# Kernel optimization log

Measured on AMD Instinct MI355X. Metric: run time of the kernel, lower is better.

The kernel has to match this reference:

```python
import math
import jax, jax.numpy as jnp
from jax import lax

D_MODEL = 1024
BATCH = 8
SEQ = 2048
DEPTH = 2
DEC_BATCH = 128
DEC_SEQ = 1
PAST_LEN = 16384

N_EVEN = (DEPTH + 1) // 2
N_ODD = DEPTH // 2
RMS_EPS = 1e-6
NORM_EPS = 1e-5

RET_HEADS = 4
RET_DK = D_MODEL // RET_HEADS // 2
RET_DV = D_MODEL // RET_HEADS
RET_QK_WIDTH = RET_HEADS * RET_DK
RET_V_WIDTH = RET_HEADS * RET_DV
RET_CHUNK = 128
ROPE_BASE = 10000.0

S5_GROUP = 16
S5_WIDTH = D_MODEL
S5_GROUPS = S5_WIDTH // S5_GROUP
S5_STATE = 64
S5_DT_MIN = 1e-3
S5_DT_MAX = 1e-1

HG_HEAD_DIM = 128
HG_WIDTH = D_MODEL
HG_HEADS = HG_WIDTH // HG_HEAD_DIM
HG_CHUNK = 64

MIX0_WIDTH = RET_V_WIDTH + S5_WIDTH
IN0_WIDTH = 2 * RET_QK_WIDTH + 2 * RET_V_WIDTH + 2 * S5_WIDTH
SPLIT0 = (RET_QK_WIDTH, 2 * RET_QK_WIDTH, 2 * RET_QK_WIDTH + RET_V_WIDTH,
          2 * RET_QK_WIDTH + 2 * RET_V_WIDTH, 2 * RET_QK_WIDTH + 2 * RET_V_WIDTH + S5_WIDTH)
IN1_WIDTH = 4 * HG_WIDTH


def rms_norm(x, w):
    x32 = x.astype(jnp.float32)
    y = x32 * lax.rsqrt(jnp.mean(x32 * x32, axis=-1, keepdims=True) + RMS_EPS)
    return y.astype(x.dtype) * w


def head_group_norm(o, w):
    mu = jnp.mean(o, axis=-1, keepdims=True)
    c = o - mu
    y = c * lax.rsqrt(jnp.mean(c * c, axis=-1, keepdims=True) + NORM_EPS)
    return y.reshape(o.shape[0], o.shape[1], -1) * w.astype(jnp.float32)


def head_rms_norm(o, w):
    y = o * lax.rsqrt(jnp.mean(o * o, axis=-1, keepdims=True) + RMS_EPS)
    return y.reshape(o.shape[0], o.shape[1], -1) * w.astype(jnp.float32)


def rotary(x, pos):
    half = x.shape[-1] // 2
    inv = ROPE_BASE ** (-jnp.arange(half, dtype=jnp.float32) / half)
    ang = pos.astype(jnp.float32)[:, None] * inv[None, :]
    cos = jnp.cos(ang)[None, :, None, :]
    sin = jnp.sin(ang)[None, :, None, :]
    x1, x2 = x[..., :half], x[..., half:]
    return jnp.concatenate([x1 * cos - x2 * sin, x1 * sin + x2 * cos], axis=-1)


def retention(q, k, v, s0):
    bsz, t, nh, _ = q.shape
    dv = v.shape[-1]
    blk = math.gcd(t, RET_CHUNK)
    nblk = t // blk
    log_gamma = jnp.log1p(-jnp.exp2(-5.0 - jnp.arange(nh, dtype=jnp.float32)))
    idx = jnp.arange(blk, dtype=jnp.float32)
    diff = idx[:, None] - idx[None, :]
    decay_mask = jnp.where(diff >= 0, jnp.exp(log_gamma[:, None, None] * jnp.maximum(diff, 0.0)), 0.0)
    q_decay = jnp.exp(log_gamma[:, None] * (idx + 1.0))[:, :, None]
    k_decay = jnp.exp(log_gamma[:, None] * (blk - 1.0 - idx))[:, :, None]
    blk_decay = jnp.exp(log_gamma * blk)[:, None, None]

    def to_blocks(a):
        return a.reshape(bsz, nblk, blk, nh, a.shape[-1]).transpose(1, 0, 3, 2, 4)

    def step(s, inp):
        qb, kb, vb = inp
        scores = jnp.einsum('bhld,bhmd->bhlm', qb, kb) * decay_mask
        o = (jnp.einsum('bhlm,bhme->bhle', scores, vb)
             + jnp.einsum('bhld,bhde->bhle', qb * q_decay, s))
        s = blk_decay * s + jnp.einsum('bhld,bhle->bhde', kb * k_decay, vb)
        return s, o

    s, o = lax.scan(step, s0, (to_blocks(q), to_blocks(k), to_blocks(v)))
    o = o.transpose(1, 0, 3, 2, 4).reshape(bsz, t, nh, dv)
    return o, s


def s5_scan(u, lam_re, lam_im, log_dt, b_re, b_im, c_re, c_im, d_skip, s0_re, s0_im):
    bsz, t, w = u.shape
    f32 = jnp.float32
    lam_re = lam_re.astype(f32); lam_im = lam_im.astype(f32)
    b_re = b_re.astype(f32); b_im = b_im.astype(f32)
    c_re = c_re.astype(f32); c_im = c_im.astype(f32)
    ug = u.reshape(bsz, t, S5_GROUPS, S5_GROUP).transpose(1, 0, 2, 3)
    dt = jnp.exp(log_dt.astype(f32))[:, None]
    mag = jnp.exp(lam_re * dt)
    ang = lam_im * dt
    lb_re = mag * jnp.cos(ang)
    lb_im = mag * jnp.sin(ang)
    nr = lb_re - 1.0
    den = lam_re * lam_re + lam_im * lam_im
    fac_re = (nr * lam_re + lb_im * lam_im) / den
    fac_im = (lb_im * lam_re - nr * lam_im) / den
    bb_re = fac_re[..., None] * b_re - fac_im[..., None] * b_im
    bb_im = fac_re[..., None] * b_im + fac_im[..., None] * b_re
    x_re = jnp.einsum('tbgc,gpc->tbgp', ug, bb_re)
    x_im = jnp.einsum('tbgc,gpc->tbgp', ug, bb_im)
    s0_re = s0_re.astype(f32); s0_im = s0_im.astype(f32)
    x_re = x_re.at[0].add(lb_re * s0_re - lb_im * s0_im)
    x_im = x_im.at[0].add(lb_re * s0_im + lb_im * s0_re)
    a_re = jnp.broadcast_to(lb_re, (t, 1, S5_GROUPS, S5_STATE))
    a_im = jnp.broadcast_to(lb_im, (t, 1, S5_GROUPS, S5_STATE))

    def combine(e1, e2):
        a1r, a1i, b1r, b1i = e1
        a2r, a2i, b2r, b2i = e2
        return (a2r * a1r - a2i * a1i, a2r * a1i + a2i * a1r,
                a2r * b1r - a2i * b1i + b2r, a2r * b1i + a2i * b1r + b2i)

    _, _, h_re, h_im = lax.associative_scan(combine, (a_re, a_im, x_re, x_im), axis=0)
    y = jnp.einsum('tbgp,gcp->tbgc', h_re, c_re) - jnp.einsum('tbgp,gcp->tbgc', h_im, c_im)
    y = y.transpose(1, 0, 2, 3).reshape(bsz, t, w) + d_skip.astype(f32) * u
    return y, h_re[-1], h_im[-1]


def hgrn2_chunkwise(q, log_f, k, i, s0):
    bsz, t, nh, dk = q.shape
    blk = math.gcd(t, HG_CHUNK)
    nblk = t // blk
    causal = jnp.tril(jnp.ones((blk, blk), dtype=bool))[:, :, None]

    def to_blocks(a):
        return a.reshape(bsz, nblk, blk, nh, a.shape[-1]).transpose(1, 0, 3, 2, 4)

    def step(s, inp):
        qb, fb, kb, ib = inp
        cum = jnp.cumsum(fb, axis=2)
        rel = cum[:, :, :, None, :] - cum[:, :, None, :, :]
        wdec = jnp.exp(jnp.where(causal, rel, -jnp.inf))
        att = jnp.einsum('bhld,bhlmd,bhmd->bhlm', qb, wdec, kb)
        o = (jnp.einsum('bhlm,bhme->bhle', att, ib)
             + jnp.einsum('bhld,bhde->bhle', qb * jnp.exp(cum), s))
        last = cum[:, :, -1:, :]
        s = (jnp.exp(last[:, :, 0, :])[..., None] * s
             + jnp.einsum('bhld,bhle->bhde', kb * jnp.exp(last - cum), ib))
        return s, o

    s, o = lax.scan(step, s0, (to_blocks(q), to_blocks(log_f), to_blocks(k), to_blocks(i)))
    o = o.transpose(1, 0, 3, 2, 4).reshape(bsz, t, nh, dk)
    return o, s


def hgrn_lower_bound(p, layer):
    sm = jax.nn.softmax(p.astype(jnp.float32), axis=0)
    return (jnp.cumsum(sm, axis=0) - sm[0])[layer]


def even_mixer(h, pos, s_ret, s5_re0, s5_im0, w_in, gn_w, lam_re, lam_im, log_dt,
               b_re, b_im, c_re, c_im, d_skip, glu_w, glu_b, w_out):
    bsz, t, _ = h.shape
    f32 = jnp.float32
    z = h @ w_in
    q, k, v, g_a, u, g_b = jnp.split(z, SPLIT0, axis=-1)
    q = rotary(q.astype(f32).reshape(bsz, t, RET_HEADS, RET_DK), pos)
    k = rotary(k.astype(f32).reshape(bsz, t, RET_HEADS, RET_DK), pos) * (RET_DK ** -0.5)
    v = v.astype(f32).reshape(bsz, t, RET_HEADS, RET_DV)
    o_ret, s_ret_new = retention(q, k, v, s_ret.astype(f32))
    a_out = head_group_norm(o_ret, gn_w).astype(h.dtype) * jax.nn.silu(g_a)
    y5, s5_re_new, s5_im_new = s5_scan(u.astype(f32), lam_re, lam_im, log_dt, b_re, b_im,
                                       c_re, c_im, d_skip, s5_re0, s5_im0)
    y5 = jax.nn.gelu(y5).astype(h.dtype)
    y5 = y5 * jax.nn.sigmoid(y5 @ glu_w + glu_b)
    b_out = y5 * jax.nn.silu(g_b)
    out = jnp.concatenate([a_out, b_out], axis=-1) @ w_out
    return out, s_ret_new, s5_re_new, s5_im_new


def odd_mixer(h, s_hg, lower_bound, w_in, norm_w, w_out):
    bsz, t, _ = h.shape
    f32 = jnp.float32
    z = h @ w_in
    q, f_raw, i, g = jnp.split(z, 4, axis=-1)
    q = jax.nn.silu(q.astype(f32))
    f_gate = lower_bound + (1.0 - lower_bound) * jax.nn.sigmoid(f_raw.astype(f32))
    log_f = jnp.log(f_gate)
    k = 1.0 - f_gate
    shp = (bsz, t, HG_HEADS, HG_HEAD_DIM)
    o, s_new = hgrn2_chunkwise(q.reshape(shp), log_f.reshape(shp), k.reshape(shp),
                               i.astype(f32).reshape(shp), s_hg.astype(f32))
    o = head_rms_norm(o, norm_w).astype(h.dtype) * jax.nn.silu(g)
    return o @ w_out, s_new


def trunk(x, pos, ret_s, s5r_s, s5i_s, hg_s, weights):
    (norm_w, final_norm_w, w_in0, ret_gn_w, s5_lam_re, s5_lam_im, s5_log_dt, s5_b_re, s5_b_im,
     s5_c_re, s5_c_im, s5_d, s5_glu_w, s5_glu_b, w_out0, w_in1, hg_lower_bounds, hg_norm_w, w_out1) = weights
    new_ret, new_s5r, new_s5i, new_hg = [], [], [], []
    for layer in range(DEPTH):
        h = rms_norm(x, norm_w[layer])
        if layer % 2 == 0:
            e = layer // 2
            mix, sr, s5r, s5i = even_mixer(h, pos, ret_s[e], s5r_s[e], s5i_s[e], w_in0[e], ret_gn_w[e],
                                           s5_lam_re[e], s5_lam_im[e], s5_log_dt[e], s5_b_re[e], s5_b_im[e],
                                           s5_c_re[e], s5_c_im[e], s5_d[e], s5_glu_w[e], s5_glu_b[e], w_out0[e])
            new_ret.append(sr.astype(x.dtype))
            new_s5r.append(s5r.astype(x.dtype))
            new_s5i.append(s5i.astype(x.dtype))
        else:
            o_idx = layer // 2
            lb = hgrn_lower_bound(hg_lower_bounds, layer)
            mix, sh = odd_mixer(h, hg_s[o_idx], lb, w_in1[o_idx], hg_norm_w[o_idx], w_out1[o_idx])
            new_hg.append(sh.astype(x.dtype))
        x = x + mix
    y = rms_norm(x, final_norm_w)
    return y, jnp.stack(new_ret), jnp.stack(new_s5r), jnp.stack(new_s5i), jnp.stack(new_hg)


def setup_inputs(seed: int = 0) -> dict:
    key = jax.random.key(seed)
    ks = jax.random.split(key, 32)
    f32 = jnp.float32

    def nrm(k, shape, scale):
        return jax.random.normal(k, shape, f32) * scale

    n_idx = jnp.arange(S5_STATE, dtype=f32)
    return {
# ... rest of the reference not shown
```

## Files before the change

### kernel.hip

```cpp
#include <hip/hip_runtime.h>
#include <hip/hip_cooperative_groups.h>
#include <cstdio>
namespace cg = cooperative_groups;

#ifndef PH_MAX
#define PH_MAX 13
#endif
#ifndef COOP
#define COOP 1
#endif

typedef unsigned short bf16_t;
typedef short bf16x8 __attribute__((ext_vector_type(8)));
typedef float f32x4 __attribute__((ext_vector_type(4)));
typedef unsigned u32x4 __attribute__((ext_vector_type(4)));
typedef unsigned u32x2 __attribute__((ext_vector_type(2)));
#define LAS __attribute__((address_space(3)))
#define DEVI __device__ __forceinline__

constexpr int TT = 2048, NBP = 8, MP = 16384, MS = 128, DM = 1024;
constexpr size_t MiB = (size_t)1 << 20;
constexpr size_t O_YP = 0, O_YS = 16777216, O_RETP = 16908288, O_RETS = 17956864, O_S5RP = 34734080, O_S5IP = 34766848,
                 O_S5RS = 34799616, O_S5IS = 35323904, O_HGP = 35848192, O_HGS = 36896768;
constexpr size_t WS_WIN0T = 0, WS_BT1 = 10 * MiB, WS_KT = 18 * MiB, WS_WGLUT = 34 * MiB, WS_WOUT0T = 36 * MiB, WS_WIN1T = 40 * MiB,
// ... 578 lines not shown
            if (k < 256) { const int s = k >> 4, cp = k & 15; v[j] = t >= s ? kg[(t - s) * 256 + c * 16 + cp] : 0.f; }
            else { const int q = k - 256, pp = q & 63; const float a = pwr[(t + 1) * 64 + pp], b = pwi[(t + 1) * 64 + pp];
                v[j] = q < 64 ? (cr[c * 64 + pp] * a - ci[c * 64 + pp] * b) : -(cr[c * 64 + pp] * b + ci[c * 64 + pp] * a); }
        }
        u32x4 o; o.x = pack2(v[0], v[1]); o.y = pack2(v[2], v[3]); o.z = pack2(v[4], v[5]); o.w = pack2(v[6], v[7]);
        *(u32x4*)(bt2 + (size_t)n * 384 + k8) = o;
    }
    bf16_t* bt1 = (bf16_t*)(ws + WS_BT1) + (size_t)g * 256 * 256;
    for (int i = tid; i < 256 * 32; i += 512) {
        const int n = i >> 5, k8 = (i & 31) * 8;
        float v[8];
#pragma unroll
        for (int j = 0; j < 8; ++j) {
            const int k = k8 + j, s = k >> 4, cp = k & 15;
            if (n >= 128) v[j] = 0.f;
            else { const int pp = n & 63; const float a = pwr[(15 - s) * 64 + pp], b = pwi[(15 - s) * 64 + pp], xr = bbr[pp * 16 + cp], xi = bbi[pp * 16 + cp];
                v[j] = n < 64 ? (a * xr - b * xi) : (a * xi + b * xr); }
        }
        u32x4 o; o.x = pack2(v[0], v[1]); o.y = pack2(v[2], v[3]); o.z = pack2(v[4], v[5]); o.w = pack2(v[6], v[7]);
        *(u32x4*)(bt1 + (size_t)n * 256 + k8) = o;
    }
}

DEVI void phase_prep(const int TIDX, const int BIDX, float* L, const Params& p) {
    const int tid = TIDX, bid = BIDX, G = gridDim.x, lane = tid & 63, wid = tid >> 6;
    char* ws = p.ws;
    for (int g = G - 1 - bid; g < 64; g += G) if (g >= 0) prep_s5_tables(TIDX, BIDX, L, p, g);
    __syncthreads();
    const int GT = G > 64 ? G - 64 : G;
    const int tb = (G > 64 && bid >= GT) ? (1 << 28) : bid;
    int jobbase = 0;
    prep_transpose(TIDX, BIDX, L, p.win0, 1024, 5120, (bf16_t*)(ws + WS_WIN0T), nullptr, true, tb, jobbase, GT);
    prep_transpose(TIDX, BIDX, L, p.gluw, 1024, 1024, (bf16_t*)(ws + WS_WGLUT), nullptr, false, tb, jobbase, GT);
    prep_transpose(TIDX, BIDX, L, p.wout0, 2048, 1024, (bf16_t*)(ws + WS_WOUT0T), nullptr, false, tb, jobbase, GT);
    prep_transpose(TIDX, BIDX, L, p.win1, 1024, 4096, (bf16_t*)(ws + WS_WIN1T), p.normw + 1024, false, tb, jobbase, GT);
    prep_transpose(TIDX, BIDX, L, p.wout1, 1024, 1024, (bf16_t*)(ws + WS_WOUT1T), nullptr, false, tb, jobbase, GT);
    bf16_t* h0 = (bf16_t*)(p.out + O_RETS); bf16_t* h0s = (bf16_t*)(ws + WS_H0S);
    for (int row = bid * 8 + wid; row < MP + 256; row += G * 8) {
        bf16_t* d = row < MP ? h0 + (size_t)row * 1024 : h0s + (size_t)(row - MP) * 1024;
        if (row >= MP + MS) { for (int i = 0; i < 4; ++i) *(u32x2*)(d + i * 256 + lane * 4) = (u32x2){0u, 0u}; continue; }
        const float* x = row < MP ? p.xp + (size_t)row * 1024 : p.xs + (size_t)(row - MP) * 1024;
        f32x4 v[4]; float s = 0.f;
#pragma unroll
        for (int i = 0; i < 4; ++i) { v[i] = *(const f32x4*)(x + i * 256 + lane * 4); s += v[i][0] * v[i][0] + v[i][1] * v[i][1] + v[i][2] * v[i][2] + v[i][3] * v[i][3]; }
        s = wave_sum(s);
        const float r = rsqrtf(s * (1.0f / 1024.0f) + 1e-6f);
#pragma unroll
        for (int i = 0; i < 4; ++i) { const f32x4 w = *(const f32x4*)(p.normw + i * 256 + lane * 4); *(u32x2*)(d + i * 256 + lane * 4) = pack4(v[i] * r * w); }
    }
    for (int i = bid * 512 + tid; i < 128 * 1024 / 8; i += G * 512) {
        const u32x4 z = {0u, 0u, 0u, 0u};
        *(u32x4*)((bf16_t*)(ws + WS_Y5S) + 128 * 1024 + (size_t)i * 8) = z;
        *(u32x4*)((bf16_t*)(ws + WS_X1SB) + 128 * 1024 + (size_t)i * 8) = z;
        *(u32x4*)((bf16_t*)(ws + WS_O1S) + 128 * 1024 + (size_t)i * 8) = z;
        *(u32x4*)((bf16_t*)(ws + WS_MIX0S) + 128 * 2048 + (size_t)i * 16) = z;
        *(u32x4*)((bf16_t*)(ws + WS_MIX0S) + 128 * 2048 + (size_t)i * 16 + 8) = z;
    }
    float* rope = (float*)(ws + WS_ROPE);
    for (int i = bid * 512 + tid; i < 2049 * 64; i += G * 512) {
        const int pr = i >> 6, j = i & 63; const double pos = pr == 2048 ? 16384.0 : (double)pr;
        const double inv = exp2(-(double)j * (13.287712379549449 / 64.0));
        const double rev = pos * inv * 0.15915494309189535; const double fr = rev - floor(rev); const double a = fr * 6.283185307179586;
        rope[pr * 128 + j] = (float)cos(a); rope[pr * 128 + 64 + j] = (float)sin(a);
    }
    float* lb = (float*)(ws + WS_LB);
    for (int i = bid * 512 + tid; i < 1024; i += G * 512) lb[i] = 1.f / (1.f + expf(p.hglb[i] - p.hglb[1024 + i]));
}

DEVI float ret_lg(int h) { return log1pf(-exp2f(-5.0f - (float)h)); }

DEVI void phase_R1(const int TIDX, const int BIDX, bf16_t* L, const Params& p) {
    const int tid = TIDX, wid = tid >> 6, lane = tid & 63, r16 = lane & 15, g = lane >> 4;
    const bf16_t* kt = (const bf16_t*)(p.ws + WS_KT); const bf16_t* vt = (const bf16_t*)(p.ws + WS_VT);
    float* kvt = p.out + O_YP;
    for (int it = BIDX; it < 512; it += gridDim.x) {
        const int bh = it >> 4, c = it & 15, h = bh & 3, t0 = c * 128; const float lg = ret_lg(h);
        __syncthreads();
        { const int d = tid >> 2, seg = tid & 3;
#pragma unroll
          for (int q = 0; q < 4; ++q) {
              const int l0 = seg * 32 + q * 8;
              const u32x4 v = *(const u32x4*)(kt + ((size_t)bh * 128 + d) * 2048 + t0 + l0);
              u32x4 o; const unsigned* vv = (const unsigned*)&v; unsigned* oo = (unsigned*)&o;
#pragma unroll
              for (int j = 0; j < 4; ++j) oo[j] = pack2(bflo(vv[j]) * __expf(lg * (float)(127 - l0 - 2 * j)), bfhi(vv[j]) * __expf(lg * (float)(126 - l0 - 2 * j)));
              *(u32x4*)(L + d * 136 + l0) = o; } }
        __syncthreads();
        bf16x8 bfr[2][4];
#pragma unroll
        for (int ct = 0; ct < 2; ++ct)
#pragma unroll
            for (int kk = 0; kk < 4; ++kk) bfr[ct][kk] = *(const bf16x8*)(vt + ((size_t)bh * 256 + wid * 32 + ct * 16 + r16) * 2048 + t0 + kk * 32 + g * 8);
#pragma unroll
        for (int rt = 0; rt < 8; ++rt) {
            f32x4 a0 = {0.f, 0.f, 0.f, 0.f}, a1 = a0;
#pragma unroll
            for (int kk = 0; kk < 4; ++kk) { const bf16x8 a = *(const bf16x8*)(L + (rt * 16 + r16) * 136 + kk * 32 + g * 8); a0 = mfma16(a, bfr[0][kk], a0); a1 = mfma16(a, bfr[1][kk], a1); }
            float* d0 = kvt + (((size_t)bh * 16 + c) * 256 + wid * 32 + r16) * 128 + rt * 16 + g * 4;
            *(f32x4*)d0 = a0; *(f32x4*)(d0 + 16 * 128) = a1;
        }
    }
}

DEVI void phase_R2(const int TIDX, const int BIDX, const Params& p) {
    float* kvt = p.out + O_YP;
    for (int i = BIDX * 512 + TIDX; i < 32 * 256 * 16; i += gridDim.x * 512) {
        const int q = i & 15, e = (i >> 4) & 255, bh = i >> 12, h = bh & 3; const float dec = __expf(ret_lg(h) * 128.f);
        f32x4 s0 = {0.f, 0.f, 0.f, 0.f}, s1 = s0;
#pragma unroll 4
        for (int c = 0; c < 16; ++c) {
            float* ptr = kvt + (((size_t)bh * 16 + c) * 256 + e) * 128 + q * 8;
            const f32x4 v0 = *(const f32x4*)ptr, v1 = *(const f32x4*)(ptr + 4);
            u32x4 o; o.x = pack2(s0[0], s0[1]); o.y = pack2(s0[2], s0[3]); o.z = pack2(s1[0], s1[1]); o.w = pack2(s1[2], s1[3]);
            *(u32x4*)ptr = o;
            s0 = s0 * dec + v0; s1 = s1 * dec + v1;
        }
        float* o = p.out + O_RETP + ((size_t)bh * 128 + q * 8) * 256 + e;
#pragma unroll
        for (int j = 0; j < 4; ++j) { o[(size_t)j * 256] = s0[j]; o[(size_t)(j + 4) * 256] = s1[j]; }
    }
}

DEVI void phase_R3(const int TIDX, const int BIDX, bf16_t* L, const Params& p) {
    const int tid = TIDX, wid = tid >> 6, lane = tid & 63, r16 = lane & 15, g = lane >> 4;
    const bf16_t* Q = (const bf16_t*)(p.ws + WS_Q); const bf16_t* KN = (const bf16_t*)(p.ws + WS_KN); const bf16_t* vt = (const bf16_t*)(p.ws + WS_VT);
    const bf16_t* sga = (const bf16_t*)(p.ws + WS_SGA); bf16_t* mix = (bf16_t*)(p.out + O_HGS);
    const float* kvt = p.out + O_YP;
    bf16_t* S = L;
    float* st = (float*)(L + 128 * 136);
    float* mr = st + 128 * 16;
    for (int it = BIDX; it < 512; it += gridDim.x) {
        const int bh = it >> 4, c = it & 15, h = bh & 3, b = bh >> 2, l0 = wid * 16; const size_t tok0 = (size_t)b * 2048 + c * 128; const float lg = ret_lg(h);
        bf16x8 qa[4];
#pragma unroll
        for (int kk = 0; kk < 4; ++kk) qa[kk] = *(const bf16x8*)(Q + (tok0 + l0 + r16) * 512 + h * 128 + kk * 32 + g * 8);
        __syncthreads();
        for (int j = 0; j < 8; ++j) {
            f32x4 sc = {0.f, 0.f, 0.f, 0.f};
            if (j <= wid) {
#pragma unroll
                for (int kk = 0; kk < 4; ++kk) sc = mfma16(qa[kk], *(const bf16x8*)(KN + (tok0 + j * 16 + r16) * 512 + h * 128 + kk * 32 + g * 8), sc);
            }
#pragma unroll
            for (int r = 0; r < 4; ++r) {
                const int li = l0 + g * 4 + r, mi = j * 16 + r16; const float v = (j <= wid && li >= mi) ? sc[r] * __expf(lg * (float)(li - mi)) : 0.f;
                S[li * 136 + mi] = f2bf(v);
            }
        }
        f32x4 acc[8][2];
#pragma unroll
        for (int rt = 0; rt < 8; ++rt) { acc[rt][0] = (f32x4){0.f, 0.f, 0.f, 0.f}; acc[rt][1] = (f32x4){0.f, 0.f, 0.f, 0.f}; }
        if (c > 0) {
            bf16x8 bs[2][4];
#pragma unroll
            for (int ct = 0; ct < 2; ++ct)
#pragma unroll
                for (int kk = 0; kk < 4; ++kk) bs[ct][kk] = *(const bf16x8*)(kvt + (((size_t)bh * 16 + c) * 256 + wid * 32 + ct * 16 + r16) * 128 + kk * 32 + g * 8);
#pragma unroll
            for (int rt = 0; rt < 8; ++rt) {
                f32x4 a0 = {0.f, 0.f, 0.f, 0.f}, a1 = a0;
#pragma unroll
                for (int kk = 0; kk < 4; ++kk) {
                    const bf16x8 q = *(const bf16x8*)(Q + (tok0 + rt * 16 + r16) * 512 + h * 128 + kk * 32 + g * 8);
                    a0 = mfma16(q, bs[0][kk], a0); a1 = mfma16(q, bs[1][kk], a1);
                }
#pragma unroll
                for (int r = 0; r < 4; ++r) { const float qd = __expf(lg * (float)(rt * 16 + g * 4 + r + 1)); a0[r] *= qd; a1[r] *= qd; }
                acc[rt][0] = a0; acc[rt][1] = a1;
                __builtin_amdgcn_sched_barrier(0);
            }
        }
        bf16x8 bv[2][4];
#pragma unroll
        for (int ct = 0; ct < 2; ++ct)
#pragma unroll
            for (int kk = 0; kk < 4; ++kk) bv[ct][kk] = *(const bf16x8*)(vt + ((size_t)bh * 256 + wid * 32 + ct * 16 + r16) * 2048 + c * 128 + kk * 32 + g * 8);
        __syncthreads();
#pragma unroll
        for (int rt = 0; rt < 8; ++rt) {
            f32x4 a0 = acc[rt][0], a1 = acc[rt][1];
#pragma unroll
            for (int kk = 0; kk < 4; ++kk) {
                if (kk <= (rt >> 1)) {
                    const bf16x8 a = *(const bf16x8*)(S + (rt * 16 + r16) * 136 + kk * 32 + g * 8);
                    a0 = mfma16(a, bv[0][kk], a0); a1 = mfma16(a, bv[1][kk], a1);
                }
            }
            acc[rt][0] = a0; acc[rt][1] = a1;
#pragma unroll
            for (int r = 0; r < 4; ++r) {
                float s1 = a0[r] + a1[r], s2 = a0[r] * a0[r] + a1[r] * a1[r];
                s1 = grp16_sum(s1); s2 = grp16_sum(s2);
                if (r16 == 0) { st[((rt * 16 + g * 4 + r) * 8 + wid) * 2] = s1; st[((rt * 16 + g * 4 + r) * 8 + wid) * 2 + 1] = s2; }
            }
            __builtin_amdgcn_sched_barrier(0);
        }
        __syncthreads();
        if (tid < 128) {
            float s1 = 0.f, s2 = 0.f;
#pragma unroll
            for (int w = 0; w < 8; ++w) { s1 += st[(tid * 8 + w) * 2]; s2 += st[(tid * 8 + w) * 2 + 1]; }
            const float mu = s1 * (1.f / 256.f), var = fmaxf(s2 * (1.f / 256.f) - mu * mu, 0.f);
            mr[tid * 2] = mu; mr[tid * 2 + 1] = rsqrtf(var + 1e-5f);
        }
        __syncthreads();
        const float gw0 = p.gnw[h * 256 + wid * 32 + r16], gw1 = p.gnw[h * 256 + wid * 32 + 16 + r16];
#pragma unroll
        for (int rt = 0; rt < 8; ++rt)
#pragma unroll
            for (int r = 0; r < 4; ++r) {
                const int row = rt * 16 + g * 4 + r; const size_t token = tok0 + row; const float mu = mr[row * 2], rs = mr[row * 2 + 1];
                const size_t o = token * 1024 + h * 256 + wid * 32 + r16;
                const float v0 = (acc[rt][0][r] - mu) * rs * gw0 * bf2f(sga[o]), v1 = (acc[rt][1][r] - mu) * rs * gw1 * bf2f(sga[o + 16]);
                mix[token * 2048 + h * 256 + wid * 32 + r16] = f2bf(v0); mix[token * 2048 + h * 256 + wid * 32 + 16 + r16] = f2bf(v1);
            }
    }
}

DEVI void phase_s5scan(const int TIDX, const int BIDX, const Params& p) {
    const int wid = TIDX >> 6, lane = TIDX & 63;
    const float* e5 = p.out + O_HGS; bf16_t* a2 = (bf16_t*)(p.ws + WS_A2); const float* lam16 = (const float*)(p.ws + WS_LAM16);
    for (int it = BIDX * 8 + wid; it < 512; it += gridDim.x * 8) {
        const int b = it >> 6, g = it & 63;
        const float ar = lam16[(g * 64 + lane) * 2], ai = lam16[(g * 64 + lane) * 2 + 1];
        float hr = 0.f, hi = 0.f;
        for (int jb = 0; jb < 128; jb += 16) {
            float er[16], ei[16];
#pragma unroll
            for (int j = 0; j < 16; ++j) { const float* ep = e5 + ((size_t)g * 1024 + b * 128 + jb + j) * 128; er[j] = ep[lane]; ei[j] = ep[64 + lane]; }
#pragma unroll
            for (int j = 0; j < 16; ++j) {
                bf16_t* hp = a2 + ((size_t)g * 1024 + b * 128 + jb + j) * 384 + 256;
                hp[lane] = f2bf(hr); hp[64 + lane] = f2bf(hi);
                const float nr = ar * hr - ai * hi + er[j], ni = ar * hi + ai * hr + ei[j];
                hr = nr; hi = ni;
            }
        }
        p.out[O_S5RP + (size_t)(b * 64 + g) * 64 + lane] = hr; p.out[O_S5IP + (size_t)(b * 64 + g) * 64 + lane] = hi;
    }
}

DEVI void phase_H1(const int TIDX, const int BIDX, bf16_t* L, const Params& p) {
    const int tid = TIDX, wid = tid >> 6, lane = tid & 63, r16 = lane & 15, g = lane >> 4;
    float* cum = (float*)(p.ws + WS_CUM); const bf16_t* itp = (const bf16_t*)(p.ws + WS_IT); float* hkv = (float*)(p.ws + WS_HKV);
    float* tot = (float*)(L + 128 * 136);
    for (int it = BIDX; it < 1024; it += gridDim.x) {
        const int bh = it >> 4, c = it & 15, h = bh & 7, b = bh >> 3; const size_t tok0 = (size_t)b * 2048 + c * 128;
        const int d = tid & 127, part = tid >> 7;
        float* col = cum + (tok0 + part * 32) * 1024 + h * 128 + d;
        float lf[32]; float s = 0.f;
#pragma unroll
        for (int l = 0; l < 32; ++l) { lf[l] = col[(size_t)l * 1024]; s += lf[l]; }
        __syncthreads();
        tot[part * 128 + d] = s;
        __syncthreads();
        float off = 0.f, last = 0.f;
#pragma unroll
        for (int pp = 0; pp < 4; ++pp) { const float t = tot[pp * 128 + d]; if (pp < part) off += t; last += t; }
        float cc = off;
#pragma unroll
        for (int l = 0; l < 32; ++l) {
            cc += lf[l]; col[(size_t)l * 1024] = cc;
            L[d * 136 + part * 32 + l] = f2bf((1.f - __expf(lf[l])) * __expf(last - cc));
        }
        __syncthreads();
        bf16x8 bfr[4];
#pragma unroll
        for (int kk = 0; kk < 4; ++kk) bfr[kk] = *(const bf16x8*)(itp + ((size_t)bh * 128 + wid * 16 + r16) * 2048 + c * 128 + kk * 32 + g * 8);
#pragma unroll
        for (int rt = 0; rt < 8; ++rt) {
            f32x4 a0 = {0.f, 0.f, 0.f, 0.f};
#pragma unroll
            for (int kk = 0; kk < 4; ++kk) a0 = mfma16(*(const bf16x8*)(L + (rt * 16 + r16) * 136 + kk * 32 + g * 8), bfr[kk], a0);
            *(f32x4*)(hkv + (((size_t)bh * 16 + c) * 128 + wid * 16 + r16) * 128 + rt * 16 + g * 4) = a0;
        }
    }
}

DEVI void phase_H2(const int TIDX, const int BIDX, const Params& p) {
    float* hkv = (float*)(p.ws + WS_HKV); const float* cum = (const float*)(p.ws + WS_CUM);
    for (int i = BIDX * 512 + TIDX; i < 64 * 128 * 16; i += gridDim.x * 512) {
        const int q = i & 15, e = (i >> 4) & 127, bh = i >> 11, h = bh & 7, b = bh >> 3;
        f32x4 s0 = {0.f, 0.f, 0.f, 0.f}, s1 = s0;
#pragma unroll 4
        for (int c = 0; c < 16; ++c) {
            float* ptr = hkv + (((size_t)bh * 16 + c) * 128 + e) * 128 + q * 8;
            const float* lp = cum + ((size_t)b * 2048 + c * 128 + 127) * 1024 + h * 128 + q * 8;
            const f32x4 v0 = *(const f32x4*)ptr, v1 = *(const f32x4*)(ptr + 4), d0 = *(const f32x4*)lp, d1 = *(const f32x4*)(lp + 4);
            u32x4 o; o.x = pack2(s0[0], s0[1]); o.y = pack2(s0[2], s0[3]); o.z = pack2(s1[0], s1[1]); o.w = pack2(s1[2], s1[3]);
            *(u32x4*)ptr = o;
#pragma unroll
            for (int j = 0; j < 4; ++j) { s0[j] = s0[j] * __expf(d0[j]) + v0[j]; s1[j] = s1[j] * __expf(d1[j]) + v1[j]; }
        }
        float* o = p.out + O_HGP + ((size_t)bh * 128 + q * 8) * 128 + e;
#pragma unroll
        for (int j = 0; j < 4; ++j) { o[(size_t)j * 128] = s0[j]; o[(size_t)(j + 4) * 128] = s1[j]; }
    }
}

DEVI void phase_H3(const int TIDX, const int BIDX, bf16_t* L, const Params& p) {
    const int tid = TIDX, wid = tid >> 6, lane = tid & 63, r16 = lane & 15, g = lane >> 4;
    const float* cum = (const float*)(p.ws + WS_CUM); const bf16_t* itp = (const bf16_t*)(p.ws + WS_IT); const float* hkv = (const float*)(p.ws + WS_HKV);
    bf16_t* q1 = (bf16_t*)(p.ws + WS_Q1); const bf16_t* sg1 = (const bf16_t*)(p.ws + WS_SG1);
    bf16_t* kt = L; bf16_t* strip = L + 128 * 136 + wid * 16 * 136;
    for (int it = BIDX; it < 1024; it += gridDim.x) {
        const int bh = it >> 4, c = it & 15, h = bh & 7, b = bh >> 3, l0 = wid * 16; const size_t tok0 = (size_t)b * 2048 + c * 128;
        const float* refp = cum + (tok0 + 63) * 1024 + h * 128;
        __syncthreads();
        { const int m = tid >> 2, seg = tid & 3; const float* cp = cum + (tok0 + m) * 1024 + h * 128 + seg * 32;
#pragma unroll
          for (int q = 0; q < 8; ++q) {
              const f32x4 cv = *(const f32x4*)(cp + q * 4), rv = *(const f32x4*)(refp + seg * 32 + q * 4);
              f32x4 pv = {0.f, 0.f, 0.f, 0.f}; if (m > 0) pv = *(const f32x4*)(cp - 1024 + q * 4);
              f32x4 o;
#pragma unroll
              for (int j = 0; j < 4; ++j) o[j] = (1.f - __expf(cv[j] - pv[j])) * __expf(rv[j] - cv[j]);
              *(u32x2*)(kt + m * 136 + seg * 32 + q * 4) = pack4(o); } }
        bf16x8 qr[4], qab[4];
#pragma unroll
        for (int kk = 0; kk < 4; ++kk) {
            const size_t o = (tok0 + l0 + r16) * 1024 + h * 128 + kk * 32 + g * 8;
            const u32x4 qq = *(const u32x4*)(q1 + o);
            const f32x4 c0 = *(const f32x4*)(cum + o), c1 = *(const f32x4*)(cum + o + 4), r0 = *(const f32x4*)(refp + kk * 32 + g * 8), r1 = *(const f32x4*)(refp + kk * 32 + g * 8 + 4);
            const unsigned* qv = (const unsigned*)&qq; u32x4 a, bb; unsigned* av = (unsigned*)&a; unsigned* bv = (unsigned*)&bb;
#pragma unroll
            for (int j = 0; j < 4; ++j) {
                const float cl = j < 2 ? c0[2 * j] : c1[2 * j - 4], ch = j < 2 ? c0[2 * j + 1] : c1[2 * j - 3];
                const float rl = j < 2 ? r0[2 * j] : r1[2 * j - 4], rh = j < 2 ? r0[2 * j + 1] : r1[2 * j - 3];
                const float ql = bflo(qv[j]), qh = bfhi(qv[j]);
                av[j] = pack2(ql * __expf(cl - rl), qh * __expf(ch - rh)); bv[j] = pack2(ql * __expf(cl), qh * __expf(ch));
            }
            qr[kk] = *(bf16x8*)&a; qab[kk] = *(bf16x8*)&bb;
        }
        __syncthreads();
        for (int j = 0; j < 8; ++j) {
            f32x4 s = {0.f, 0.f, 0.f, 0.f};
            if (j <= wid) {
#pragma unroll
                for (int kk = 0; kk < 4; ++kk) s = mfma16(qr[kk], *(const bf16x8*)(kt + (j * 16 + r16) * 136 + kk * 32 + g * 8), s);
            }
#pragma unroll
            for (int r = 0; r < 4; ++r) {
                const int li = l0 + g * 4 + r, mi = j * 16 + r16; const float v = (j <= wid && li >= mi) ? s[r] : 0.f;
                strip[(g * 4 + r) * 136 + mi] = f2bf(v);
            }
        }
        f32x4 acc[8];
#pragma unroll
        for (int jt = 0; jt < 8; ++jt) acc[jt] = (f32x4){0.f, 0.f, 0.f, 0.f};
        if (c > 0) {
            const float* sb = hkv + ((size_t)bh * 16 + c) * 128 * 128;
#pragma unroll
            for (int jt = 0; jt < 8; ++jt)
#pragma unroll
                for (int kk = 0; kk < 4; ++kk) acc[jt] = mfma16(qab[kk], *(const bf16x8*)(sb + (size_t)(jt * 16 + r16) * 128 + kk * 32 + g * 8), acc[jt]);
        }
        __syncthreads();
        for (int kk = 0; kk <= (wid >> 1); ++kk) {
            const bf16x8 a = *(const bf16x8*)(strip + r16 * 136 + kk * 32 + g * 8);
#pragma unroll
            for (int jt = 0; jt < 8; ++jt) acc[jt] = mfma16(a, *(const bf16x8*)(itp + ((size_t)bh * 128 + jt * 16 + r16) * 2048 + c * 128 + kk * 32 + g * 8), acc[jt]);
        }
        float rs[4];
#pragma unroll
        for (int r = 0; r < 4; ++r) {
            float q = 0.f;
#pragma unroll
            for (int jt = 0; jt < 8; ++jt) q += acc[jt][r] * acc[jt][r];
            q = grp16_sum(q); rs[r] = rsqrtf(q * (1.f / 128.f) + 1e-6f);
        }
#pragma unroll
        for (int jt = 0; jt < 8; ++jt) {
            const int e = jt * 16 + r16; const float gw = p.hgnw[h * 128 + e];
#pragma unroll
            for (int r = 0; r < 4; ++r) {
                const size_t token = tok0 + l0 + g * 4 + r;
                q1[token * 1024 + h * 128 + e] = f2bf(acc[jt][r] * rs[r] * gw * bf2f(sg1[token * 1024 + h * 128 + e]));
            }
        }
    }
}

DEVI void phase_ss5(const int TIDX, const int BIDX, const Params& p) {
    const int wid = TIDX >> 6, lane = TIDX & 63;
    const float* zs = (const float*)(p.ws + WS_ZS); const float* bbg = (const float*)(p.ws + WS_BBG); const float* lam1 = (const float*)(p.ws + WS_LAM1);
    bf16_t* y5s = (bf16_t*)(p.ws + WS_Y5S);
    for (int it = BIDX * 8 + wid; it < 128 * 64; it += gridDim.x * 8) {
        const int b = it >> 6, g = it & 63;
        float u[16];
#pragma unroll
        for (int c = 0; c < 16; ++c) u[c] = zs[(size_t)b * 5120 + 3072 + g * 16 + c];
        float xr = 0.f, xi = 0.f;
#pragma unroll
        for (int c = 0; c < 16; ++c) { xr += bbg[((g * 64 + lane) * 16 + c) * 2] * u[c]; xi += bbg[((g * 64 + lane) * 16 + c) * 2 + 1] * u[c]; }
        const float ar = lam1[(g * 64 + lane) * 2], ai = lam1[(g * 64 + lane) * 2 + 1];
        const float sr = p.s5r[(size_t)(b * 64 + g) * 64 + lane], si = p.s5i[(size_t)(b * 64 + g) * 64 + lane];
        const float hr = ar * sr - ai * si + xr, hi = ar * si + ai * sr + xi;
        p.out[O_S5RS + (size_t)(b * 64 + g) * 64 + lane] = hr; p.out[O_S5IS + (size_t)(b * 64 + g) * 64 + lane] = hi;
        float mine = 0.f;
#pragma unroll
        for (int c = 0; c < 16; ++c) {
            float v = p.cre[(g * 16 + c) * 64 + lane] * hr - p.cim[(g * 16 + c) * 64 + lane] * hi;
            v = wave_sum(v);
            if (lane == c) mine = v + p.s5d[g * 16 + c] * u[c];
        }
        if (lane < 16) y5s[(size_t)b * 1024 + g * 16 + lane] = f2bf(gelu_(mine));
    }
}

DEVI void phase_sret(const int TIDX, const int BIDX, float* L, const Params& p) {
    const int tid = TIDX, lane = tid & 63, wid = tid >> 6;
    const float* zs = (const float*)(p.ws + WS_ZS); bf16_t* mix = (bf16_t*)(p.ws + WS_MIX0S);
    float* qs = L; float* ks = L + 128; float* red = L + 256; float* st = L + 768;
    for (int it = BIDX; it < 512; it += gridDim.x) {
        const int b = it >> 2, h = it & 3, e = tid & 255, half = tid >> 8; const float gam = 1.0f - exp2f(-5.0f - (float)h);
        __syncthreads();
        if (tid < 128) qs[tid] = zs[(size_t)b * 5120 + h * 128 + tid]; else if (tid < 256) ks[tid - 128] = zs[(size_t)b * 5120 + 512 + h * 128 + tid - 128];
        const float v = zs[(size_t)b * 5120 + 1024 + h * 256 + e];
        __syncthreads();
        const float* s0 = p.sret + ((size_t)it * 128 + half * 64) * 256 + e; float* so = p.out + O_RETS + ((size_t)it * 128 + half * 64) * 256 + e;
        float o = 0.f;
#pragma unroll 8
        for (int d = 0; d < 64; ++d) { const float s = gam * s0[(size_t)d * 256] + ks[half * 64 + d] * v; so[(size_t)d * 256] = s; o += qs[half * 64 + d] * s; }
        red[tid] = o;
        __syncthreads();
        float tot = 0.f;
        if (tid < 256) { tot = red[tid] + red[tid + 256]; const float s = wave_sum(tot); if (lane == 0) st[wid] = s; }
        __syncthreads();
        const float mu = (st[0] + st[1] + st[2] + st[3]) * (1.f / 256.f);
        __syncthreads();
        if (tid < 256) { const float dd = tot - mu; const float s = wave_sum(dd * dd); if (lane == 0) st[wid] = s; }
        __syncthreads();
        const float rs = rsqrtf((st[0] + st[1] + st[2] + st[3]) * (1.f / 256.f) + 1e-5f);
        if (tid < 256) mix[(size_t)b * 2048 + h * 256 + e] = f2bf((tot - mu) * rs * p.gnw[h * 256 + e] * zs[(size_t)b * 5120 + 2048 + h * 256 + e]);
    }
}

DEVI void phase_shg(const int TIDX, const int BIDX, float* L, const Params& p) {
    const int tid = TIDX, lane = tid & 63, wid = tid >> 6;
    const float* z1 = (const float*)(p.ws + WS_Z1S); bf16_t* o1s = (bf16_t*)(p.ws + WS_O1S);
    float* qs = L; float* fs = L + 128; float* red = L + 256; float* st = L + 768;
    for (int it = BIDX; it < 1024; it += gridDim.x) {
        const int b = it >> 3, h = it & 7, e = tid & 127, qt = tid >> 7;
        __syncthreads();
        if (tid < 128) qs[tid] = z1[(size_t)b * 4096 + h * 128 + tid]; else if (tid < 256) fs[tid - 128] = z1[(size_t)b * 4096 + 1024 + h * 128 + tid - 128];
        const float iv = z1[(size_t)b * 4096 + 2048 + h * 128 + e];
        __syncthreads();
        const float* s0 = p.shg + ((size_t)it * 128 + qt * 32) * 128 + e; float* so = p.out + O_HGS + ((size_t)it * 128 + qt * 32) * 128 + e;
        float o = 0.f;
#pragma unroll 8
        for (int d = 0; d < 32; ++d) { const float f = fs[qt * 32 + d]; const float s = f * s0[(size_t)d * 128] + (1.f - f) * iv; so[(size_t)d * 128] = s; o += qs[qt * 32 + d] * s; }
        red[tid] = o;
        __syncthreads();
        float tot = 0.f;
        if (tid < 128) { tot = red[tid] + red[tid + 128] + red[tid + 256] + red[tid + 384]; const float s = wave_sum(tot * tot); if (lane == 0) st[wid] = s; }
        __syncthreads();
        const float rs = rsqrtf((st[0] + st[1]) * (1.f / 128.f) + 1e-6f);
        if (tid < 128) o1s[(size_t)b * 1024 + h * 128 + e] = f2bf(tot * rs * p.hgnw[h * 128 + e] * z1[(size_t)b * 4096 + 3072 + h * 128 + e]);
    }
}

DEVI void phase_final(const int TIDX, const int BIDX, const Params& p) {
    const int wid = TIDX >> 6, lane = TIDX & 63;
    for (int row = BIDX * 8 + wid; row < MP + MS; row += gridDim.x * 8) {
        const bool smp = row >= MP; const size_t r = smp ? row - MP : row;
        float* x = p.out + (smp ? O_YS : O_YP) + r * 1024;
        f32x4 v[4]; float s = 0.f;
#pragma unroll
        for (int i = 0; i < 4; ++i) { v[i] = *(const f32x4*)(x + i * 256 + lane * 4); s += v[i][0] * v[i][0] + v[i][1] * v[i][1] + v[i][2] * v[i][2] + v[i][3] * v[i][3]; }
        s = wave_sum(s);
        const float rs = rsqrtf(s * (1.0f / 1024.0f) + 1e-6f);
#pragma unroll
        for (int i = 0; i < 4; ++i) { const f32x4 w = *(const f32x4*)(p.fnormw + i * 256 + lane * 4); *(f32x4*)(x + i * 256 + lane * 4) = v[i] * rs * w; }
    }
}

#define GRID_SYNC() do { asm volatile("s_waitcnt vmcnt(0) lgkmcnt(0)" ::: "memory"); cg::this_grid().sync(); } while (0)
constexpr int NPHASE = 13;
__global__ void __launch_bounds__(512, 2) mega(Params p0) {
    extern __shared__ __attribute__((aligned(16))) unsigned char shm[];
    LAS unsigned char* lds = (LAS unsigned char*)shm;
    const int G = gridDim.x;
#define OPQ int oz; asm volatile("s_mov_b32 %0, 0" : "=s"(oz)); int ozv; asm volatile("v_mov_b32 %0, 0" : "=v"(ozv)); \
    Params p = p0; p.ws = p0.ws + oz; p.out = p0.out + oz; const int TIDX = threadIdx.x + ozv, BIDX = blockIdx.x + oz; (void)TIDX; (void)BIDX;
    int my_xcc, my_rank;
    {
        int* sh = (int*)shm;
        if (threadIdx.x == 0) {
            const unsigned x = (unsigned)__builtin_amdgcn_s_getreg((3 << 11) | 20) & 7u;
            sh[0] = (int)x; sh[1] = (int)__hip_atomic_fetch_add((unsigned*)(p0.ws + WS_XCNT) + x * 32, 1u, __ATOMIC_RELAXED, __HIP_MEMORY_SCOPE_AGENT);
        }
        __syncthreads();
        my_xcc = __builtin_amdgcn_readfirstlane(sh[0]); my_rank = __builtin_amdgcn_readfirstlane(sh[1]);
        __syncthreads();
    }
    int gc = blockIdx.x;
    int ph_start = p0.ph_lo;
    if (ph_start == 0) {
        { OPQ phase_prep(TIDX, BIDX, (float*)shm, p); }
#if COOP
        GRID_SYNC();
        {
            bool ok = gridDim.x == 256;
            for (int x = 0; x < 8; ++x) ok = ok && (__hip_atomic_load((unsigned*)(p0.ws + WS_XCNT) + x * 32, __ATOMIC_RELAXED, __HIP_MEMORY_SCOPE_AGENT) == 32u);
            if (ok) gc = my_rank * 8 + my_xcc;
        }
#endif
        ph_start = 1;
    }
    for (int ph = ph_start; ph < p0.ph_hi; ++ph) {
        int la = -1, lb = -1, K = 1024, lda = 1024, ldb = 1024;
        switch (ph) {
        case 1: la = L_IN0; lb = L_IN0S; break;
        case 2: la = L_GA; K = 256; lda = 384; ldb = 256; break;
        case 4: la = L_GB; K = 384; lda = 384; ldb = 384; break;
        case 5: la = L_GLU; lb = L_GLUS; break;
        case 6: la = L_OUT0; lb = L_OUT0S; K = 2048; lda = 2048; ldb = 2048; break;
        case 7: la = L_IN1; lb = L_IN1S; break;
        case 11: la = L_OUT1; lb = L_OUT1S; break;
        default: break;
        }
        for (int jj = 0; jj < 2; ++jj) {
            const int l = jj ? lb : la;
            if (l < 0) continue;
            OPQ
            Sched S; S.list = l; S.G = G; S.c = jj ? G - 1 - gc : gc + oz; S.wsp = p.ws; S.outp = p.out;
            gemm_phase(TIDX, lds, K, lda, ldb, l == L_GLU, S, p);
        }
        __syncthreads();
        switch (ph) {
        case 2: { { OPQ phase_R1(TIDX, BIDX, (bf16_t*)shm, p); } __syncthreads(); { OPQ phase_sret(TIDX, BIDX, (float*)shm, p); } { OPQ phase_ss5(TIDX, BIDX, p); } } break;
        case 3: { { OPQ phase_s5scan(TIDX, BIDX, p); } { OPQ phase_R2(TIDX, BIDX, p); } } break;
        case 4: { OPQ phase_R3(TIDX, BIDX, (bf16_t*)shm, p); } break;
        case 8: { { OPQ phase_H1(TIDX, BIDX, (bf16_t*)shm, p); } __syncthreads(); { OPQ phase_shg(TIDX, BIDX, (float*)shm, p); } } break;
        case 9: { OPQ phase_H2(TIDX, BIDX, p); } break;
        case 10: { OPQ phase_H3(TIDX, BIDX, (bf16_t*)shm, p); } break;
        case 12: { OPQ phase_final(TIDX, BIDX, p); } break;
        default: break;
        }
#if COOP
        if (ph + 1 < p0.ph_hi) GRID_SYNC();
#endif
    }
}

extern "C" void kernel_launch(void* const* d_in, const int* in_sizes, int n_in, void* d_out, int out_size, void* d_ws, size_t ws_size, hipStream_t stream) {
    constexpr size_t kDynLds = 131072;
    static int grid_blocks = 0;
    if (!grid_blocks) {
        hipFuncSetAttribute((const void*)mega, hipFuncAttributeMaxDynamicSharedMemorySize, (int)kDynLds);
        int dev = 0, cus = 0, per_cu = 0;
        hipGetDevice(&dev);
        hipDeviceGetAttribute(&cus, hipDeviceAttributeMultiprocessorCount, dev);
        hipOccupancyMaxActiveBlocksPerMultiprocessor(&per_cu, mega, 512, kDynLds);
        if (per_cu < 1) per_cu = 1;
        grid_blocks = cus;
        if (grid_blocks > 256) grid_blocks = 256;
    }
    Params p{};
    const float** f = (const float**)&p;
    for (int i = 0; i < 25; ++i) f[i] = (const float*)d_in[i];
    p.out = (float*)d_out; p.ws = (char*)d_ws;
#if COOP
    p.ph_lo = 0; p.ph_hi = PH_MAX;
    hipMemsetAsync((char*)d_ws + WS_XCNT, 0, 1024, stream);
    void* args[] = {&p};
    hipError_t e = hipLaunchCooperativeKernel((const void*)mega, dim3(grid_blocks), dim3(512), args, kDynLds, stream);
    if (e != hipSuccess) fprintf(stderr, "cooperative launch failed: %s (grid %d)\n", hipGetErrorString(e), grid_blocks);
#else
    for (int ph = 0; ph < NPHASE; ++ph) {
        p.ph_lo = ph; p.ph_hi = ph + 1;
        hipLaunchKernelGGL(mega, dim3(grid_blocks), dim3(512), kDynLds, stream, p);
    }
#endif
}
```

Before: 1.787 ms.

## Split HGRN2 chunk output phase by output columns per wave to cut redundant loads

In the HGRN2 intra/inter-chunk output phase, each wave now owns a 16-column slice of the value dimension instead of a 16-row strip of tokens. The full score matrix and the decayed query tile are staged in LDS, and each wave loads its slice of the inter-chunk state and input tiles into registers once. Before, every wave re-read the whole tiles from global memory. Per-row RMS norms are reduced across waves through a small LDS buffer, which adds two barriers and raises LDS use per block. That higher LDS footprint may lower occupancy.

```diff
diff --git a/kernel.hip b/kernel.hip
--- a/kernel.hip
+++ b/kernel.hip
@@ -904,7 +904,9 @@
     const int tid = TIDX, wid = tid >> 6, lane = tid & 63, r16 = lane & 15, g = lane >> 4;
     const float* cum = (const float*)(p.ws + WS_CUM); const bf16_t* itp = (const bf16_t*)(p.ws + WS_IT); const float* hkv = (const float*)(p.ws + WS_HKV);
     bf16_t* q1 = (bf16_t*)(p.ws + WS_Q1); const bf16_t* sg1 = (const bf16_t*)(p.ws + WS_SG1);
-    bf16_t* kt = L; bf16_t* strip = L + 128 * 136 + wid * 16 * 136;
+    bf16_t* kt = L; bf16_t* S = L + 128 * 136; bf16_t* QA = L + 2 * 128 * 136;
+    float* st = (float*)(L + 3 * 128 * 136);
+    float* rsn = st + 128 * 8;
     for (int it = BIDX; it < 1024; it += gridDim.x) {
         const int bh = it >> 4, c = it & 15, h = bh & 7, b = bh >> 3, l0 = wid * 16; const size_t tok0 = (size_t)b * 2048 + c * 128;
         const float* refp = cum + (tok0 + 63) * 1024 + h * 128;
@@ -918,7 +920,7 @@
 #pragma unroll
               for (int j = 0; j < 4; ++j) o[j] = (1.f - __expf(cv[j] - pv[j])) * __expf(rv[j] - cv[j]);
               *(u32x2*)(kt + m * 136 + seg * 32 + q * 4) = pack4(o); } }
-        bf16x8 qr[4], qab[4];
+        bf16x8 qr[4];
 #pragma unroll
         for (int kk = 0; kk < 4; ++kk) {
             const size_t o = (tok0 + l0 + r16) * 1024 + h * 128 + kk * 32 + g * 8;
@@ -932,54 +934,64 @@
                 const float ql = bflo(qv[j]), qh = bfhi(qv[j]);
                 av[j] = pack2(ql * __expf(cl - rl), qh * __expf(ch - rh)); bv[j] = pack2(ql * __expf(cl), qh * __expf(ch));
             }
-            qr[kk] = *(bf16x8*)&a; qab[kk] = *(bf16x8*)&bb;
+            qr[kk] = *(bf16x8*)&a;
+            *(u32x4*)(QA + (l0 + r16) * 136 + kk * 32 + g * 8) = bb;
+        }
+        bf16x8 bi[4], bs[4];
+#pragma unroll
+        for (int kk = 0; kk < 4; ++kk) {
+            bi[kk] = *(const bf16x8*)(itp + ((size_t)bh * 128 + wid * 16 + r16) * 2048 + c * 128 + kk * 32 + g * 8);
+            bs[kk] = *(const bf16x8*)(hkv + (((size_t)bh * 16 + c) * 128 + wid * 16 + r16) * 128 + kk * 32 + g * 8);
         }
         __syncthreads();
         for (int j = 0; j < 8; ++j) {
-            f32x4 s = {0.f, 0.f, 0.f, 0.f};
+            f32x4 sc = {0.f, 0.f, 0.f, 0.f};
             if (j <= wid) {
 #pragma unroll
-                for (int kk = 0; kk < 4; ++kk) s = mfma16(qr[kk], *(const bf16x8*)(kt + (j * 16 + r16) * 136 + kk * 32 + g * 8), s);
+                for (int kk = 0; kk < 4; ++kk) sc = mfma16(qr[kk], *(const bf16x8*)(kt + (j * 16 + r16) * 136 + kk * 32 + g * 8), sc);
             }
 #pragma unroll
             for (int r = 0; r < 4; ++r) {
-                const int li = l0 + g * 4 + r, mi = j * 16 + r16; const float v = (j <= wid && li >= mi) ? s[r] : 0.f;
-                strip[(g * 4 + r) * 136 + mi] = f2bf(v);
-            }
-        }
+                const int li = l0 + g * 4 + r, mi = j * 16 + r16; const float v = (j <= wid && li >= mi) ? sc[r] : 0.f;
+                S[li * 136 + mi] = f2bf(v);
+            }
+        }
+        __syncthreads();
         f32x4 acc[8];
 #pragma unroll
-        for (int jt = 0; jt < 8; ++jt) acc[jt] = (f32x4){0.f, 0.f, 0.f, 0.f};
-        if (c > 0) {
-            const float* sb = hkv + ((size_t)bh * 16 + c) * 128 * 128;
-#pragma unroll
-            for (int jt = 0; jt < 8; ++jt)
-#pragma unroll
-                for (int kk = 0; kk < 4; ++kk) acc[jt] = mfma16(qab[kk], *(const bf16x8*)(sb + (size_t)(jt * 16 + r16) * 128 + kk * 32 + g * 8), acc[jt]);
-        }
-        __syncthreads();
-        for (int kk = 0; kk <= (wid >> 1); ++kk) {
-            const bf16x8 a = *(const bf16x8*)(strip + r16 * 136 + kk * 32 + g * 8);
-#pragma unroll
-            for (int jt = 0; jt < 8; ++jt) acc[jt] = mfma16(a, *(const bf16x8*)(itp + ((size_t)bh * 128 + jt * 16 + r16) * 2048 + c * 128 + kk * 32 + g * 8), acc[jt]);
-        }
-        float rs[4];
-#pragma unroll
-        for (int r = 0; r < 4; ++r) {
-            float q = 0.f;
-#pragma unroll
-            for (int jt = 0; jt < 8; ++jt) q += acc[jt][r] * acc[jt][r];
-            q = grp16_sum(q); rs[r] = rsqrtf(q * (1.f / 128.f) + 1e-6f);
-        }
-#pragma unroll
-        for (int jt = 0; jt < 8; ++jt) {
-            const int e = jt * 16 + r16; const float gw = p.hgnw[h * 128 + e];
+        for (int rt = 0; rt < 8; ++rt) {
+            f32x4 a0 = {0.f, 0.f, 0.f, 0.f};
+            if (c > 0) {
+#pragma unroll
+                for (int kk = 0; kk < 4; ++kk) a0 = mfma16(*(const bf16x8*)(QA + (rt * 16 + r16) * 136 + kk * 32 + g * 8), bs[kk], a0);
+            }
+#pragma unroll
+            for (int kk = 0; kk < 4; ++kk) {
+                if (kk <= (rt >> 1)) a0 = mfma16(*(const bf16x8*)(S + (rt * 16 + r16) * 136 + kk * 32 + g * 8), bi[kk], a0);
+            }
+            acc[rt] = a0;
 #pragma unroll
             for (int r = 0; r < 4; ++r) {
-                const size_t token = tok0 + l0 + g * 4 + r;
-                q1[token * 1024 + h * 128 + e] = f2bf(acc[jt][r] * rs[r] * gw * bf2f(sg1[token * 1024 + h * 128 + e]));
-            }
-        }
+                const float s2 = grp16_sum(a0[r] * a0[r]);
+                if (r16 == 0) st[(rt * 16 + g * 4 + r) * 8 + wid] = s2;
+            }
+        }
+        __syncthreads();
+        if (tid < 128) {
+            float s2 = 0.f;
+#pragma unroll
+            for (int w = 0; w < 8; ++w) s2 += st[tid * 8 + w];
+            rsn[tid] = rsqrtf(s2 * (1.f / 128.f) + 1e-6f);
+        }
+        __syncthreads();
+        const float gw = p.hgnw[h * 128 + wid * 16 + r16];
+#pragma unroll
+        for (int rt = 0; rt < 8; ++rt)
+#pragma unroll
+            for (int r = 0; r < 4; ++r) {
+                const int row = rt * 16 + g * 4 + r; const unsigned o = ((unsigned)tok0 + row) * 1024u + h * 128 + wid * 16 + r16;
+                q1[o] = f2bf(acc[rt][r] * rsn[row] * gw * bf2f(sg1[o]));
+            }
     }
 }
 
```

New measurement: 1.777 ms. About the same (-0.6%).
